# Performance work log

Hardware: AMD Instinct MI355X
Metric: run time of the kernel (lower is better)

Reference implementation:

```python
"""Hybrid bidirectional encoder layer (Hymba-style parallel head groups), applied with shared
weights to two request batches.

Inputs:
  x_prompt (BATCH, SEQ, D_MODEL), x_sample (DEC_BATCH, DEC_SEQ, D_MODEL), plus layer weights
  stacked along a leading DEPTH axis.
Outputs:
  (y_prompt (BATCH, SEQ, D_MODEL), y_sample (DEC_BATCH, DEC_SEQ, D_MODEL))

Per layer:
  h = RMSNorm(x); one combined input projection -> [q | k | v | conformer GLU input]
  group A: windowed (+-128) grouped-query attention, QK-norm, ALiBi, learned per-head sink,
           computed in banded 128-query blocks against 384-key bands
  group B: Conformer conv module: GLU -> depthwise conv (31, centred) -> LayerNorm -> swish
  x += concat(A, B) @ W_out   (W_out rows of group B act as the Conformer final pointwise projection)
  x += W_down( silu(dwconv3(h2 W_gate)) * (h2 W_up) ),  h2 = RMSNorm(x)
"""
import jax, jax.numpy as jnp
from jax import lax
import numpy as np

D_MODEL = 1024
BATCH = 8
SEQ = 2048
DEPTH = 1
DEC_BATCH = 2
DEC_SEQ = 8192

HEAD_DIM = 64
N_HEADS = 8
N_KV_HEADS = 2
ATTN_W = N_HEADS * HEAD_DIM
KV_W = N_KV_HEADS * HEAD_DIM
CONV_W = D_MODEL - ATTN_W
CONV_K = 31
WINDOW = 128
BLOCK = 128
D_FF = 2816
FFN_CONV_K = 3
IN_W = ATTN_W + 2 * KV_W + 2 * CONV_W
NEG_INF = -1e30


def _rms(x, g, eps=1e-6):
    xf = x.astype(jnp.float32)
    y = xf * lax.rsqrt(jnp.mean(xf * xf, axis=-1, keepdims=True) + eps)
    return (y * g.astype(jnp.float32)).astype(x.dtype)


def _layernorm(x, g, b, eps=1e-5):
    xf = x.astype(jnp.float32)
    mu = jnp.mean(xf, axis=-1, keepdims=True)
    var = jnp.mean(jnp.square(xf - mu), axis=-1, keepdims=True)
    y = (xf - mu) * lax.rsqrt(var + eps)
    return (y * g.astype(jnp.float32) + b.astype(jnp.float32)).astype(x.dtype)


def _dwconv(x, w, b):
    K, C = w.shape
    y = lax.conv_general_dilated(
        x, w[:, None, :].astype(x.dtype), window_strides=(1,),
        padding=[(K // 2, K // 2)], dimension_numbers=("NWC", "WIO", "NWC"),
        feature_group_count=C)
    return y + b.astype(x.dtype)


def _alibi_slopes(n):
    return jnp.asarray(np.array([2.0 ** (-8.0 * (h + 1) / n) for h in range(n)], dtype=np.float32))


def _window_attention(q, k, v, sink):
    B, T, H, hd = q.shape
    KVH = k.shape[2]
    G = H // KVH
    nb = T // BLOCK
    qb = q.reshape(B, nb, BLOCK, KVH, G, hd).astype(jnp.float32)

    def band(t):
        tb = t.reshape(B, nb, BLOCK, KVH, hd)
        tp = jnp.pad(tb, ((0, 0), (1, 1), (0, 0), (0, 0), (0, 0)))
        return jnp.concatenate([tp[:, :-2], tp[:, 1:-1], tp[:, 2:]], axis=2)

    kb = band(k).astype(jnp.float32)
    vb = band(v)
    s = jnp.einsum("bnqkgd,bnskd->bnkgqs", qb, kb) * (hd ** -0.5)

    blk = jnp.arange(nb)[:, None]
    qpos = blk * BLOCK + jnp.arange(BLOCK)[None, :]
    kpos = (blk - 1) * BLOCK + jnp.arange(3 * BLOCK)[None, :]
    dist = jnp.abs(qpos[:, :, None] - kpos[:, None, :])
    valid = (dist <= WINDOW) & (kpos[:, None, :] >= 0) & (kpos[:, None, :] < T)
    slopes = _alibi_slopes(H).reshape(KVH, G)
    bias = -slopes[None, :, :, None, None] * dist[:, None, None].astype(jnp.float32)
    s = jnp.where(valid[:, None, None], s + bias[None], NEG_INF)

    sink_col = jnp.broadcast_to(sink.astype(jnp.float32).reshape(1, 1, KVH, G, 1, 1), s.shape[:-1] + (1,))
    p = jax.nn.softmax(jnp.concatenate([s, sink_col], axis=-1), axis=-1)[..., :-1]
    o = jnp.einsum("bnkgqs,bnskd->bnqkgd", p.astype(v.dtype), vb)
    return o.reshape(B, T, H * hd)


def _layer(x, norm1_g, w_in, q_norm_g, k_norm_g, attn_sink, conv_dw_w, conv_dw_b,
           conv_ln_g, conv_ln_b, w_out, norm2_g, ffn_w_gate, ffn_w_up, ffn_dw_w,
           ffn_dw_b, ffn_w_down):
    B, T, _ = x.shape
    h = _rms(x, norm1_g)
    proj = h @ w_in
    q, k, v, c = jnp.split(proj, [ATTN_W, ATTN_W + KV_W, ATTN_W + 2 * KV_W], axis=-1)
    q = _rms(q.reshape(B, T, N_HEADS, HEAD_DIM), q_norm_g)
    k = _rms(k.reshape(B, T, N_KV_HEADS, HEAD_DIM), k_norm_g)
    v = v.reshape(B, T, N_KV_HEADS, HEAD_DIM)
    attn = _window_attention(q, k, v, attn_sink)
    a, gate = jnp.split(c, 2, axis=-1)
    u = a * jax.nn.sigmoid(gate)
    u = _dwconv(u, conv_dw_w, conv_dw_b)
    u = jax.nn.silu(_layernorm(u, conv_ln_g, conv_ln_b))
    x = x + jnp.concatenate([attn, u], axis=-1) @ w_out
    h2 = _rms(x, norm2_g)
    g = jax.nn.silu(_dwconv(h2 @ ffn_w_gate, ffn_dw_w, ffn_dw_b))
    x = x + (g * (h2 @ ffn_w_up)) @ ffn_w_down
    return x


def _trunk(x, norm1_g, w_in, q_norm_g, k_norm_g, attn_sink, conv_dw_w, conv_dw_b,
           conv_ln_g, conv_ln_b, w_out, norm2_g, ffn_w_gate, ffn_w_up, ffn_dw_w,
           ffn_dw_b, ffn_w_down):
    for l in range(DEPTH):
        x = _layer(x, norm1_g[l], w_in[l], q_norm_g[l], k_norm_g[l], attn_sink[l],
                   conv_dw_w[l], conv_dw_b[l], conv_ln_g[l], conv_ln_b[l], w_out[l],
                   norm2_g[l], ffn_w_gate[l], ffn_w_up[l], ffn_dw_w[l], ffn_dw_b[l],
                   ffn_w_down[l])
    return x


def setup_inputs(seed: int = 0) -> dict:
    key = jax.random.key(seed)
    ks = jax.random.split(key, 20)
    f32 = jnp.float32
    nrm = lambda k, shape, s: jax.random.normal(k, shape, dtype=f32) * s
    L = DEPTH
    return {
        "x_prompt": nrm(ks[0], (BATCH, SEQ, D_MODEL), 1.0),
        "x_sample": nrm(ks[1], (DEC_BATCH, DEC_SEQ, D_MODEL), 1.0),
        "norm1_g": 1.0 + nrm(ks[2], (L, D_MODEL), 0.02),
        "w_in": nrm(ks[3], (L, D_MODEL, IN_W), D_MODEL ** -0.5),
        "q_norm_g": 1.0 + nrm(ks[4], (L, HEAD_DIM), 0.02),
        "k_norm_g": 1.0 + nrm(ks[5], (L, HEAD_DIM), 0.02),
        "attn_sink": nrm(ks[6], (L, N_HEADS), 0.5),
        "conv_dw_w": nrm(ks[7], (L, CONV_K, CONV_W), CONV_K ** -0.5),
        "conv_dw_b": nrm(ks[8], (L, CONV_W), 0.02),
        "conv_ln_g": 1.0 + nrm(ks[9], (L, CONV_W), 0.02),
        "conv_ln_b": nrm(ks[10], (L, CONV_W), 0.02),
        "w_out": nrm(ks[11], (L, D_MODEL, D_MODEL), D_MODEL ** -0.5),
        "norm2_g": 1.0 + nrm(ks[12], (L, D_MODEL), 0.02),
        "ffn_w_gate": nrm(ks[13], (L, D_MODEL, D_FF), D_MODEL ** -0.5),
        "ffn_w_up": nrm(ks[14], (L, D_MODEL, D_FF), D_MODEL ** -0.5),
        "ffn_dw_w": nrm(ks[15], (L, FFN_CONV_K, D_FF), FFN_CONV_K ** -0.5),
        "ffn_dw_b": nrm(ks[16], (L, D_FF), 0.02),
        "ffn_w_down": nrm(ks[17], (L, D_FF, D_MODEL), D_FF ** -0.5),
    }


def reference(x_prompt, x_sample, norm1_g, w_in, q_norm_g, k_norm_g, attn_sink, conv_dw_w,
              conv_dw_b, conv_ln_g, conv_ln_b, w_out, norm2_g, ffn_w_gate, ffn_w_up,
              ffn_dw_w, ffn_dw_b, ffn_w_down):
    y_prompt = _trunk(x_prompt, norm1_g, w_in, q_norm_g, k_norm_g, attn_sink, conv_dw_w,
                      conv_dw_b, conv_ln_g, conv_ln_b, w_out, norm2_g, ffn_w_gate, ffn_w_up,
                      ffn_dw_w, ffn_dw_b, ffn_w_down)
    y_sample = _trunk(x_sample, norm1_g, w_in, q_norm_g, k_norm_g, attn_sink, conv_dw_w,
                      conv_dw_b, conv_ln_g, conv_ln_b, w_out, norm2_g, ffn_w_gate, ffn_w_up,
                      ffn_dw_w, ffn_dw_b, ffn_w_down)
    return (y_prompt, y_sample)
```

## Files before the change

kernel.hip:

```cpp
#include <hip/hip_runtime.h>
#include <hip/hip_cooperative_groups.h>
#include <cstdio>
#include <cstdint>
namespace cg = cooperative_groups;
namespace pg8 {
#define PG8_LAS __attribute__((address_space(3)))
typedef unsigned short bf16_t;
typedef short bf16x8 __attribute__((ext_vector_type(8)));
typedef float f32x4 __attribute__((ext_vector_type(4)));
typedef unsigned u32x4 __attribute__((ext_vector_type(4)));
constexpr int BM = 256, BK = 64, HALF = 128, HTB = HALF * BK * 2  , STAGE_BYTES = 8 * HTB, NXCD = 8, WGM = 8;

__host__ __device__ __forceinline__ int lds_byte(int r, int c) { const int st = (r >> 4) * 2 + (c >> 5), rr = r & 15, cc = c & 31, ob = rr * 64 + cc * 2; return st * 1024 + (ob ^ (((ob >> 9) & 1) << 5)); }
__host__ __device__ __forceinline__ void stage_rc(int b, int& R, int& C) { const int st = b / 1024, sb = b % 1024, swz = sb ^ (((sb >> 9) & 1) << 5); R = (st >> 1) * 16 + swz / 64; C = (st & 1) * 32 + (swz % 64) / 2; }
__host__ __device__ __forceinline__ int perm32(int rho) { const int n = rho >> 4, i = rho & 15; return 8 * (i >> 2) + 4 * n + (i & 3); }

struct Unit { int pm, pn; };
struct Gemm { const bf16_t* A; const bf16_t* Bt; int M, N, K; };

struct StaticOrder {
    int nM, nN, nwg, G, c, rep = 1;
    __host__ __device__ void init(int M, int N, int G_, int c_) { nM = M / BM; nN = N / BM; nwg = nM * nN; G = G_; c = c_; }
    __host__ __device__ bool next(int i, Unit& u) const {
        const int rounds = (nwg - c + G - 1) / G; if (i >= rep * rounds) return false; const long L = (long)(i % rounds) * G + c;
        int wgid = (int)L; { const int q = nwg / NXCD, r = nwg % NXCD, xcd = wgid % NXCD, off = wgid / NXCD; wgid = (xcd < r ? xcd * (q + 1) : r * (q + 1) + (xcd - r) * q) + off; }
        const int nig = WGM * nN, gid = wgid / nig, fm = gid * WGM, gsz = (nM - fm) < WGM ? (nM - fm) : WGM;
        u.pm = fm + ((wgid % nig) % gsz); u.pn = (wgid % nig) / gsz; return true;
    }
    __device__ __forceinline__ void a_ready(const Unit&) const {}
    __device__ __forceinline__ void done(const Unit&) const {}
};

__device__ __forceinline__ unsigned cvt_pk_bf16(float lo, float hi) { unsigned r; asm volatile("v_cvt_pk_bf16_f32 %0, %1, %2" : "=v"(r) : "v"(lo), "v"(hi)); return r; }
typedef float f32x2 __attribute__((ext_vector_type(2)));
constexpr int M_TOK = 32768, DM = 1024, M_PROMPT = 16384, T_PROMPT = 2048, T_SAMPLE = 8192, DFF = 2816;
constexpr float LOG2E = 1.4426950408889634f;
constexpr float QSCALE = 0.125f * LOG2E;
__device__ __forceinline__ void seq_bounds(int row, int& s0, int& s1) {
    if (row < M_PROMPT) { s0 = row & ~(T_PROMPT - 1); s1 = s0 + T_PROMPT; }
    else { s0 = M_PROMPT + ((row - M_PROMPT) & ~(T_SAMPLE - 1)); s1 = s0 + T_SAMPLE; }
}
__device__ __forceinline__ float fast_sigmoid(float v) { return __builtin_amdgcn_rcpf(1.0f + __builtin_amdgcn_exp2f(-LOG2E * v)); }
__device__ __forceinline__ float fast_silu(float v) { return v * fast_sigmoid(v); }

struct EpiInProj {
    static constexpr bool PERM = true, AFTER_DRAIN = false;
    bf16_t* Q; bf16_t* Kb; bf16_t* VT; bf16_t* U; const float* gq; const float* gk;
    __device__ __forceinline__ void operator()(f32x4 (&acc)[2][2][4][2], const Unit& u, int wr, int wc, int fr, int fq) const {
        asm volatile("" : "+v"(fr), "+v"(fq));
        const int row0 = u.pm * BM + wr * 64 + fr;
        if (u.pn < 3) {
            const bool isq = u.pn < 2, isk = (u.pn == 2) && (wc < 2);
            if (isq || isk) {
                const float* g = isq ? gq : gk; const float sc = isq ? QSCALE : 1.0f;
                f32x4 gv[2][2];
#pragma unroll
                for (int bj = 0; bj < 2; ++bj)
#pragma unroll
                    for (int n = 0; n < 2; ++n) gv[bj][n] = *(const f32x4*)(g + 32 * bj + 8 * fq + 4 * n) * sc;
                bf16_t* dst = isq ? (Q + (size_t)(u.pn * 4 + wc) * 64) : (Kb + (size_t)wc * 64);
                const int pitch = isq ? 512 : 128;
#pragma unroll
                for (int ai = 0; ai < 2; ++ai)
#pragma unroll
                    for (int m = 0; m < 4; ++m) {
                        float s = 0.f;
#pragma unroll
                        for (int bj = 0; bj < 2; ++bj)
#pragma unroll
                            for (int n = 0; n < 2; ++n) { const f32x4 x = acc[ai][bj][m][n]; s += (x[0] * x[0] + x[1] * x[1]) + (x[2] * x[2] + x[3] * x[3]); }
                        s += __shfl_xor(s, 16); s += __shfl_xor(s, 32);
                        const float rs = __builtin_amdgcn_rsqf(s * (1.0f / 64.0f) + 1e-6f);
                        bf16_t* rowp = dst + (size_t)(row0 + ai * HALF + m * 16) * pitch + 8 * fq;
#pragma unroll
                        for (int bj = 0; bj < 2; ++bj) {
                            const f32x4 v0 = acc[ai][bj][m][0] * rs * gv[bj][0], v1 = acc[ai][bj][m][1] * rs * gv[bj][1];
                            u32x4 w; w.x = cvt_pk_bf16(v0[0], v0[1]); w.y = cvt_pk_bf16(v0[2], v0[3]); w.z = cvt_pk_bf16(v1[0], v1[1]); w.w = cvt_pk_bf16(v1[2], v1[3]);
                            *(u32x4*)(rowp + 32 * bj) = w;
                        }
// ... 5 lines not shown
#pragma unroll
                    for (int m = 0; m < 4; ++m) {
                        const int row = row0 + ai * HALF + m * 16;
#pragma unroll
                        for (int bj = 0; bj < 2; ++bj)
#pragma unroll
                            for (int n = 0; n < 2; ++n) {
                                const f32x4 x = acc[ai][bj][m][n]; const int d0 = 32 * bj + 8 * fq + 4 * n;
                                const unsigned p01 = cvt_pk_bf16(x[0], x[1]), p23 = cvt_pk_bf16(x[2], x[3]);
                                vt[(size_t)(d0 + 0) * M_TOK + row] = (bf16_t)(p01 & 0xffffu); vt[(size_t)(d0 + 1) * M_TOK + row] = (bf16_t)(p01 >> 16);
                                vt[(size_t)(d0 + 2) * M_TOK + row] = (bf16_t)(p23 & 0xffffu); vt[(size_t)(d0 + 3) * M_TOK + row] = (bf16_t)(p23 >> 16);
                            }
                    }
            }
        } else {
            bf16_t* dst = U + (size_t)(u.pn - 3) * 128 + 32 * wc + 8 * fq;
#pragma unroll
            for (int ai = 0; ai < 2; ++ai)
#pragma unroll
                for (int m = 0; m < 4; ++m) {
                    f32x4 o[2];
#pragma unroll
                    for (int n = 0; n < 2; ++n) { const f32x4 a = acc[ai][0][m][n], g = acc[ai][1][m][n];
#pragma unroll
                        for (int j = 0; j < 4; ++j) o[n][j] = a[j] * fast_sigmoid(g[j]); }
                    u32x4 w; w.x = cvt_pk_bf16(o[0][0], o[0][1]); w.y = cvt_pk_bf16(o[0][2], o[0][3]); w.z = cvt_pk_bf16(o[1][0], o[1][1]); w.w = cvt_pk_bf16(o[1][2], o[1][3]);
                    *(u32x4*)(dst + (size_t)(row0 + ai * HALF + m * 16) * 512) = w;
                }
        }
    }
};

struct EpiOutProj {
    static constexpr bool PERM = true, AFTER_DRAIN = false;
    const float* xp; const float* xs; bf16_t* delta; bf16_t* x1b; float* ssq; PG8_LAS float* red;
    __device__ __forceinline__ void operator()(f32x4 (&acc)[2][2][4][2], const Unit& u, int wr, int wc, int fr, int fq) const {
        asm volatile("" : "+v"(fr), "+v"(fq));
        const int row0 = u.pm * BM + wr * 64 + fr, col0 = u.pn * BM + wc * 32 + 8 * fq;
        const float* xb = (u.pm * BM < M_PROMPT) ? xp : (xs - (size_t)M_PROMPT * DM);
#pragma unroll
        for (int ai = 0; ai < 2; ++ai)
#pragma unroll
            for (int m = 0; m < 4; ++m) {
                const int row = row0 + ai * HALF + m * 16; const size_t ro = (size_t)row * DM + col0; float s = 0.f;
#pragma unroll
                for (int bj = 0; bj < 2; ++bj) {
                    const f32x4 a0 = acc[ai][bj][m][0], a1 = acc[ai][bj][m][1];
                    const f32x4 v0 = a0 + *(const f32x4*)(xb + ro + bj * HALF), v1 = a1 + *(const f32x4*)(xb + ro + bj * HALF + 4);
                    s += ((v0[0] * v0[0] + v0[1] * v0[1]) + (v0[2] * v0[2] + v0[3] * v0[3])) + ((v1[0] * v1[0] + v1[1] * v1[1]) + (v1[2] * v1[2] + v1[3] * v1[3]));
                    u32x4 w; w.x = cvt_pk_bf16(a0[0], a0[1]); w.y = cvt_pk_bf16(a0[2], a0[3]); w.z = cvt_pk_bf16(a1[0], a1[1]); w.w = cvt_pk_bf16(a1[2], a1[3]);
                    *(u32x4*)(delta + ro + bj * HALF) = w;
                    u32x4 y; y.x = cvt_pk_bf16(v0[0], v0[1]); y.y = cvt_pk_bf16(v0[2], v0[3]); y.z = cvt_pk_bf16(v1[0], v1[1]); y.w = cvt_pk_bf16(v1[2], v1[3]);
                    *(u32x4*)(x1b + ro + bj * HALF) = y;
                }
                s += __shfl_xor(s, 16); s += __shfl_xor(s, 32);
                if (fq == 0) red[(ai * HALF + wr * 64 + m * 16 + fr) * 4 + wc] = s;
            }
        __syncthreads();
        const int t = threadIdx.x;
        if (t < 256) { const f32x4 v = *(const PG8_LAS f32x4*)(red + t * 4); ssq[(size_t)(u.pm * BM + t) * 4 + u.pn] = (v[0] + v[1]) + (v[2] + v[3]); }
    }
};

struct EpiGateUp {
    static constexpr bool PERM = true, AFTER_DRAIN = false;
    bf16_t* act; float* ge; float* ue; const float* ssq; const float* cw; const float* cb;
    static constexpr int ncols = DFF, chbase = 0;
    __device__ __forceinline__ void operator()(f32x4 (&acc)[2][2][4][2], const Unit& u, int wr, int wc, int fr, int fq) const {
        asm volatile("" : "+v"(fr), "+v"(fq));
        const int lane = fr + 16 * fq;
        const int ch0 = u.pn * 128 + 32 * wc + 8 * fq;
        const int lprev = (lane & 48) | ((fr + 15) & 15), lnext = (lane & 48) | ((fr + 1) & 15);
#pragma unroll
        for (int ai = 0; ai < 2; ++ai) {
            const int crow0 = u.pm * BM + ai * HALF + wr * 64;
            const int chunk = crow0 >> 6;
#pragma unroll
            for (int m = 0; m < 4; ++m) {
                const f32x4 a = *(const f32x4*)(ssq + (size_t)(crow0 + m * 16 + fr) * 4);
                const float t = (a[0] + a[1]) + (a[2] + a[3]);
                const float rstd = __builtin_amdgcn_rsqf(t * (1.0f / 1024.0f) + 1e-6f);
#pragma unroll
                for (int n = 0; n < 2; ++n) { acc[ai][0][m][n] *= rstd; acc[ai][1][m][n] *= rstd; }
            }
            if (fr < 2) {
                float* g = ge + ((size_t)chunk * 4 + fr) * ncols + ch0;
                *(f32x4*)g = acc[ai][0][0][0]; *(f32x4*)(g + 4) = acc[ai][0][0][1];
                if (fr == 0) { float* q = ue + ((size_t)chunk * 2) * ncols + ch0; *(f32x4*)q = acc[ai][1][0][0]; *(f32x4*)(q + 4) = acc[ai][1][0][1]; }
            }
            if (fr >= 14) {
                float* g = ge + ((size_t)chunk * 4 + (fr - 12)) * ncols + ch0;
                *(f32x4*)g = acc[ai][0][3][0]; *(f32x4*)(g + 4) = acc[ai][0][3][1];
                if (fr == 15) { float* q = ue + ((size_t)chunk * 2 + 1) * ncols + ch0; *(f32x4*)q = acc[ai][1][3][0]; *(f32x4*)(q + 4) = acc[ai][1][3][1]; }
            }
        }
#pragma unroll
        for (int n = 0; n < 2; ++n) {
            const int gc = chbase + ch0 + 4 * n;
            const f32x4 w0 = *(const f32x4*)(cw + gc), w1 = *(const f32x4*)(cw + DFF + gc), w2 = *(const f32x4*)(cw + 2 * DFF + gc), bb = *(const f32x4*)(cb + gc);
#pragma unroll
            for (int ai = 0; ai < 2; ++ai) {
                const int crow0 = u.pm * BM + ai * HALF + wr * 64;
                float o[4][4];
#pragma unroll
                for (int j = 0; j < 4; ++j) {
                    float R[4], L[4];
#pragma unroll
                    for (int m = 0; m < 4; ++m) { R[m] = __shfl(acc[ai][0][m][n][j], lprev); L[m] = __shfl(acc[ai][0][m][n][j], lnext); }
#pragma unroll
                    for (int m = 0; m < 4; ++m) {
                        const float pv = (m > 0 && fr == 0) ? R[m > 0 ? m - 1 : 0] : R[m];
                        const float nx = (m < 3 && fr == 15) ? L[m < 3 ? m + 1 : 3] : L[m];
                        const float cv = bb[j] + w0[j] * pv + w1[j] * acc[ai][0][m][n][j] + w2[j] * nx;
                        o[m][j] = fast_silu(cv) * acc[ai][1][m][n][j];
                    }
                }
#pragma unroll
                for (int m = 0; m < 4; ++m) {
                    const bool edge = (m == 0 && fr == 0) || (m == 3 && fr == 15);
                    if (!edge) { uint2 w; w.x = cvt_pk_bf16(o[m][0], o[m][1]); w.y = cvt_pk_bf16(o[m][2], o[m][3]);
                        *(uint2*)(act + (size_t)(crow0 + m * 16 + fr) * ncols + ch0 + 4 * n) = w; }
                }
                __builtin_amdgcn_sched_barrier(0);
            }
        }
    }
};

struct EpiDown {
    static constexpr bool PERM = true, AFTER_DRAIN = false;
    const float* xp; const float* xs; const bf16_t* delta; float* out;
    __device__ __forceinline__ void operator()(f32x4 (&acc)[2][2][4][2], const Unit& u, int wr, int wc, int fr, int fq) const {
        asm volatile("" : "+v"(fr), "+v"(fq));
        const int row0 = u.pm * BM + wr * 64 + fr, col0 = u.pn * BM + wc * 32 + 8 * fq;
        const float* xb = (u.pm * BM < M_PROMPT) ? xp : (xs - (size_t)M_PROMPT * DM);
#pragma unroll
        for (int ai = 0; ai < 2; ++ai)
#pragma unroll
            for (int m = 0; m < 4; ++m) { const size_t ro = (size_t)(row0 + ai * HALF + m * 16) * DM + col0;
#pragma unroll
                for (int bj = 0; bj < 2; ++bj) {
                    const u32x4 d = *(const u32x4*)(delta + ro + bj * HALF);
                    const f32x4 x0 = *(const f32x4*)(xb + ro + bj * HALF), x1 = *(const f32x4*)(xb + ro + bj * HALF + 4);
                    f32x4 d0, d1;
                    d0[0] = __uint_as_float(d.x << 16); d0[1] = __uint_as_float(d.x & 0xffff0000u); d0[2] = __uint_as_float(d.y << 16); d0[3] = __uint_as_float(d.y & 0xffff0000u);
                    d1[0] = __uint_as_float(d.z << 16); d1[1] = __uint_as_float(d.z & 0xffff0000u); d1[2] = __uint_as_float(d.w << 16); d1[3] = __uint_as_float(d.w & 0xffff0000u);
                    *(f32x4*)(out + ro + bj * HALF) = (x0 + d0) + acc[ai][bj][m][0];
                    *(f32x4*)(out + ro + bj * HALF + 4) = (x1 + d1) + acc[ai][bj][m][1];
                } }
    }
};
template <class Epi, class Sched, bool ALIGN_EPI = false, bool SP2 = false>
__device__ __forceinline__ void gemm_phase(PG8_LAS unsigned char* lds, const Gemm g, const Sched& S, const Epi& E) {
    const int tid = threadIdx.x, wid = __builtin_amdgcn_readfirstlane(tid >> 6), lane = tid & 63, wr = wid >> 2, wc = wid & 3, fr = lane & 15, fq = lane >> 4;
    const int K = g.K, nt = K / BK;
    unsigned voffA[2], voffB[2];
#pragma unroll
    for (int i = 0; i < 2; ++i) { int R, C; stage_rc(tid * 16 + i * 8192, R, C); const int Rb = Epi::PERM ? ((R & ~31) + perm32(R & 31)) : R;
        voffA[i] = (unsigned)(R * K + C) * 2u; voffB[i] = (unsigned)(Rb * K + C) * 2u; }
    const size_t kstep = (size_t)(BK * 2);
    const size_t hstep = (size_t)HALF * K * 2;
    const size_t tstep = 2 * hstep;
    const unsigned ldsw = (unsigned)wid * 1024u;
    const int aoff = lds_byte(wr * 64 + fr, fq * 8), boff = lds_byte(wc * 32 + fr, fq * 8);
#define PG8_SA(b, h) (((b) * 2 + (h)) * HTB)
#define PG8_SB(b, h) ((4 + (b) * 2 + (h)) * HTB)
#define PG8_STAGE(bufoff, gbase, voff) do { _Pragma("unroll") for (int _i = 0; _i < 2; ++_i) \
        __builtin_amdgcn_global_load_lds((const unsigned*)((const char*)(gbase) + (voff)[_i]), (PG8_LAS unsigned*)(lds + (bufoff) + ldsw + _i * 8192), 16, 0, 0); } while (0)
#define PG8_LDA(dst, b, h) do { _Pragma("unroll") for (int m = 0; m < 4; ++m) _Pragma("unroll") for (int k = 0; k < 2; ++k) dst[m][k] = *(const PG8_LAS bf16x8*)(lds + PG8_SA(b, h) + aoff + m * 2048 + k * 1024); } while (0)
#define PG8_LDB(dst, b, h) do { _Pragma("unroll") for (int n = 0; n < 2; ++n) _Pragma("unroll") for (int k = 0; k < 2; ++k) dst[n][k] = *(const PG8_LAS bf16x8*)(lds + PG8_SB(b, h) + boff + n * 2048 + k * 1024); } while (0)
#define PG8_MMA(ai, bj, At, Bt) do { __builtin_amdgcn_s_setprio(1); _Pragma("unroll") for (int m = 0; m < 4; ++m) _Pragma("unroll") for (int n = 0; n < 2; ++n) _Pragma("unroll") for (int k = 0; k < 2; ++k) \
        acc[ai][bj][m][n] = __builtin_amdgcn_mfma_f32_16x16x32_bf16(Bt[n][k], At[m][k], acc[ai][bj][m][n], 0, 0, 0); __builtin_amdgcn_s_setprio(0); } while (0)
#define PG8_WAIT_V(n) asm volatile("s_waitcnt vmcnt(" #n ")" ::: "memory")
#define PG8_WAIT_L(n) asm volatile("s_waitcnt lgkmcnt(" #n ")" ::: "memory")
#define PG8_BAR __builtin_amdgcn_s_barrier()
#define PG8_SCHED __builtin_amdgcn_sched_barrier(0)
    Unit cur, nxt; int ui = 0;
    if (!S.next(0, cur)) return;
    f32x4 acc[2][2][4][2];
#pragma unroll
    for (int a = 0; a < 2; ++a)
#pragma unroll
        for (int b = 0; b < 2; ++b)
#pragma unroll
            for (int m = 0; m < 4; ++m)
#pragma unroll
                for (int n = 0; n < 2; ++n) acc[a][b][m][n] = (f32x4){0.f, 0.f, 0.f, 0.f};
    bf16x8 At[4][2], B0[2][2], B1[2][2];
    const char* cA = (const char*)g.A + (size_t)cur.pm * tstep; const char* cB = (const char*)g.Bt + (size_t)cur.pn * tstep;
    S.a_ready(cur);
    if constexpr (SP2) {
        PG8_STAGE(PG8_SB(0, 0), cB, voffB); PG8_STAGE(PG8_SB(0, 1), cB + hstep, voffB); PG8_STAGE(PG8_SA(0, 0), cA, voffA); PG8_STAGE(PG8_SA(0, 1), cA + hstep, voffA);
        if (wr == 1) PG8_BAR;
        PG8_WAIT_V(2); PG8_BAR;
        PG8_STAGE(PG8_SB(1, 0), cB + kstep, voffB); PG8_STAGE(PG8_SA(1, 0), cA + kstep, voffA); PG8_STAGE(PG8_SB(1, 1), cB + hstep + kstep, voffB);
        PG8_WAIT_V(6); PG8_BAR;
    } else {
        PG8_STAGE(PG8_SB(0, 0), cB, voffB); PG8_STAGE(PG8_SA(0, 0), cA, voffA); PG8_STAGE(PG8_SB(0, 1), cB + hstep, voffB); PG8_STAGE(PG8_SA(0, 1), cA + hstep, voffA);
        if (wr == 1) PG8_BAR;
        PG8_WAIT_V(4); PG8_BAR;
        PG8_STAGE(PG8_SB(1, 0), cB + kstep, voffB); PG8_STAGE(PG8_SA(1, 0), cA + kstep, voffA); PG8_STAGE(PG8_SB(1, 1), cB + hstep + kstep, voffB);
        PG8_WAIT_V(6); PG8_BAR;
    }
    for (;;) {
        const bool has_next = S.next(ui + 1, nxt);
        const char* nA = has_next ? (const char*)g.A + (size_t)nxt.pm * tstep : cA; const char* nB = has_next ? (const char*)g.Bt + (size_t)nxt.pn * tstep : cB;
        for (int t = 0; t < nt; t += 2) {
            const bool last = (t == nt - 2);
            const char* a1 = cA + (size_t)(t + 1) * kstep;
            const char* a2 = last ? nA : cA + (size_t)(t + 2) * kstep; const char* b2 = last ? nB : cB + (size_t)(t + 2) * kstep;
            const char* a3 = a2 + kstep; const char* b3 = b2 + kstep;
            if (last && has_next) S.a_ready(nxt);
            if constexpr (SP2) {
            PG8_LDB(B0, 0, 0); PG8_LDB(B1, 0, 1); PG8_SCHED; PG8_LDA(At, 0, 0); PG8_STAGE(PG8_SA(1, 1), a1 + hstep, voffA);
            PG8_WAIT_V(8); PG8_WAIT_L(0); PG8_BAR; PG8_MMA(0, 0, At, B0); PG8_MMA(0, 1, At, B1); PG8_BAR; PG8_SCHED;
            PG8_LDA(At, 0, 1); PG8_STAGE(PG8_SB(0, 0), b2, voffB); PG8_STAGE(PG8_SB(0, 1), b2 + hstep, voffB); PG8_STAGE(PG8_SA(0, 0), a2, voffA);
            PG8_WAIT_V(8); PG8_WAIT_L(0); PG8_BAR; PG8_MMA(1, 0, At, B0); PG8_MMA(1, 1, At, B1); PG8_BAR; PG8_SCHED;
            PG8_LDB(B0, 1, 0); PG8_LDB(B1, 1, 1); PG8_SCHED; PG8_LDA(At, 1, 0); PG8_STAGE(PG8_SA(0, 1), a2 + hstep, voffA);
            PG8_WAIT_V(8); PG8_WAIT_L(0); PG8_BAR; PG8_MMA(0, 0, At, B0); PG8_MMA(0, 1, At, B1); PG8_BAR; PG8_SCHED;
            PG8_LDA(At, 1, 1); PG8_STAGE(PG8_SB(1, 0), b3, voffB); PG8_STAGE(PG8_SB(1, 1), b3 + hstep, voffB); PG8_STAGE(PG8_SA(1, 0), a3, voffA);
            PG8_WAIT_V(8); PG8_WAIT_L(0); PG8_BAR; PG8_MMA(1, 0, At, B0); PG8_MMA(1, 1, At, B1); PG8_BAR; PG8_SCHED;
            } else {
            PG8_LDB(B0, 0, 0); PG8_SCHED; PG8_LDA(At, 0, 0); PG8_STAGE(PG8_SA(1, 1), a1 + hstep, voffA);
            PG8_WAIT_L(8); PG8_BAR; PG8_WAIT_L(0); PG8_MMA(0, 0, At, B0); PG8_BAR; PG8_SCHED;
            PG8_LDB(B1, 0, 1); PG8_STAGE(PG8_SB(0, 0), b2, voffB);
            PG8_BAR; PG8_WAIT_L(0); PG8_MMA(0, 1, At, B1); PG8_BAR;
            PG8_LDA(At, 0, 1); PG8_STAGE(PG8_SA(0, 0), a2, voffA);
            PG8_BAR; PG8_WAIT_L(0); PG8_MMA(1, 0, At, B0); PG8_BAR; PG8_SCHED;
            PG8_STAGE(PG8_SB(0, 1), b2 + hstep, voffB);
            PG8_WAIT_V(6); PG8_BAR; PG8_MMA(1, 1, At, B1); PG8_BAR;
            PG8_LDB(B0, 1, 0); PG8_SCHED; PG8_LDA(At, 1, 0); PG8_STAGE(PG8_SA(0, 1), a2 + hstep, voffA);
            PG8_WAIT_L(8); PG8_BAR; PG8_WAIT_L(0); PG8_MMA(0, 0, At, B0); PG8_BAR; PG8_SCHED;
            PG8_LDB(B1, 1, 1); PG8_STAGE(PG8_SB(1, 0), b3, voffB);
            PG8_BAR; PG8_WAIT_L(0); PG8_MMA(0, 1, At, B1); PG8_BAR;
            PG8_LDA(At, 1, 1); PG8_STAGE(PG8_SA(1, 0), a3, voffA);
            PG8_BAR; PG8_WAIT_L(0); PG8_MMA(1, 0, At, B0); PG8_BAR; PG8_SCHED;
            PG8_STAGE(PG8_SB(1, 1), b3 + hstep, voffB);
            PG8_WAIT_V(6); PG8_BAR; PG8_MMA(1, 1, At, B1); PG8_BAR;
            }
        }
        if constexpr (ALIGN_EPI) { if (wr == 0) PG8_BAR; }
        if constexpr (!Epi::AFTER_DRAIN) { E(acc, cur, wr, wc, fr, fq); S.done(cur); }
        if (!has_next) break;
#pragma unroll
        for (int a = 0; a < 2; ++a)
#pragma unroll
            for (int b = 0; b < 2; ++b)
#pragma unroll
                for (int m = 0; m < 4; ++m)
#pragma unroll
                    for (int n = 0; n < 2; ++n) acc[a][b][m][n] = (f32x4){0.f, 0.f, 0.f, 0.f};
        cur = nxt; cA = nA; cB = nB; ++ui;
        if constexpr (ALIGN_EPI) { if (wr == 1) PG8_BAR; }
    }
    PG8_WAIT_V(0);
    if constexpr (!ALIGN_EPI) { if (wr == 0) PG8_BAR; }
    PG8_BAR;
    if constexpr (Epi::AFTER_DRAIN) { E.fused(acc, cur, wr, wc, fr, fq, lds, wid, lane); S.done(cur); }
#undef PG8_SA
#undef PG8_SB
#undef PG8_STAGE
#undef PG8_LDA
#undef PG8_LDB
#undef PG8_MMA
#undef PG8_WAIT_V
#undef PG8_WAIT_L
#undef PG8_BAR
#undef PG8_SCHED
}
}
#define LAS __attribute__((address_space(3)))
typedef unsigned short bf16;
typedef unsigned v4u __attribute__((ext_vector_type(4)));
typedef unsigned v2u __attribute__((ext_vector_type(2)));
typedef float f32x4 __attribute__((ext_vector_type(4)));
typedef float f32x16 __attribute__((ext_vector_type(16)));
typedef short bf16x8 __attribute__((ext_vector_type(8)));
typedef short s16x4 __attribute__((ext_vector_type(4)));
using pg8::cvt_pk_bf16; using pg8::M_TOK; using pg8::DM; using pg8::M_PROMPT; using pg8::DFF; using pg8::LOG2E; using pg8::seq_bounds; using pg8::fast_silu; using pg8::fast_sigmoid;
constexpr int NWAVES = 8, NTHR = 512;
constexpr int LDS_BYTES = 147456;
constexpr size_t MiB = 1u << 20;
constexpr size_t WS_WIN = 0, WS_WO = 4 * MiB, WS_WD = 6 * MiB, WS_SSQ = 12 * MiB, WS_BAR = 12 * MiB + 512 * 1024, BAR_BYTES = 16384;
constexpr size_t WS_H = 16 * MiB;
constexpr size_t WS_Q = 80 * MiB, WS_K = 112 * MiB, WS_VT = 120 * MiB, WS_U = 128 * MiB;
// ... 79 lines not shown
    }
    for (int c = tid; c < 64 * 48; c += NTHR) {
        const int d = c / 48, part = c % 48, i = part * 8;
        if (i >= vlo && i < vhi) { const v4u v = *(const v4u*)(VT + (size_t)(kvh * 64 + d) * M_TOK + band0 + i);
            LAS v2u* p = (LAS v2u*)(lds + LDS_VOFF + d * VP + part * 16); p[0] = (v2u){v.x, v.y}; p[1] = (v2u){v.z, v.w}; }
    }
    __syncthreads();
    const int hl = wave >> 1, head = kvh * 4 + hl, r = lane & 31, h = lane >> 5;
    const float slope2 = LOG2E * __builtin_amdgcn_exp2f(-(float)(head + 1));
    const float sink = A.attn_sink[head];
    const float m2 = LOG2E * fmaxf(bound, sink), sinkterm = __builtin_amdgcn_exp2f(LOG2E * sink - m2);
#pragma unroll 1
    for (int qs = 0; qs < 2; ++qs) {
        const int qt = 128 + 64 * (wave & 1) + 32 * qs;
        const bf16* qrow = Q + (size_t)(band0 + qt + r) * 512 + head * 64 + 8 * h;
        bf16x8 qf[4];
#pragma unroll
        for (int kk = 0; kk < 4; ++kk) qf[kk] = *(const bf16x8*)(qrow + 16 * kk);
        f32x16 O0, O1;
#pragma unroll
        for (int i = 0; i < 16; ++i) { O0[i] = 0.f; O1[i] = 0.f; }
        float lsum = 0.f;
        const int kb_lo = max(qt - 128, vlo), kb_hi = min(qt + 160, vhi);
#pragma unroll 1
        for (int kb = kb_lo; kb < kb_hi; kb += 32) {
            f32x16 S;
#pragma unroll
            for (int i = 0; i < 16; ++i) S[i] = -m2;
            const LAS unsigned char* kp = lds + LDS_KOFF + (kb + r) * KP + h * 16;
#pragma unroll
            for (int kk = 0; kk < 4; ++kk) { const bf16x8 kf = *(const LAS bf16x8*)(kp + kk * 32); S = __builtin_amdgcn_mfma_f32_32x32x16_bf16(kf, qf[kk], S, 0, 0, 0); }
            const float dbase = (float)(qt + r - kb - 4 * h);
            float p[16];
#pragma unroll
            for (int i = 0; i < 16; ++i) {
                const float d = dbase - (float)((i & 3) + 8 * (i >> 2));
                const float t = S[i] - slope2 * fabsf(d);
                const float e = __builtin_amdgcn_exp2f(t);
                p[i] = (fabsf(d) <= 128.0f) ? e : 0.f; lsum += p[i];
            }
#pragma unroll
            for (int s = 0; s < 2; ++s) {
                v4u pk; pk.x = cvt_pk_bf16(p[8 * s], p[8 * s + 1]); pk.y = cvt_pk_bf16(p[8 * s + 2], p[8 * s + 3]); pk.z = cvt_pk_bf16(p[8 * s + 4], p[8 * s + 5]); pk.w = cvt_pk_bf16(p[8 * s + 6], p[8 * s + 7]);
                const bf16x8 ps = __builtin_bit_cast(bf16x8, pk);
                const LAS unsigned char* vp = lds + LDS_VOFF + r * VP + (kb + 16 * s + 4 * h) * 2;
                { const s16x4 lo = *(const LAS s16x4*)(vp), hi = *(const LAS s16x4*)(vp + 16);
                  const bf16x8 vf = __builtin_shufflevector(lo, hi, 0, 1, 2, 3, 4, 5, 6, 7); O0 = __builtin_amdgcn_mfma_f32_32x32x16_bf16(vf, ps, O0, 0, 0, 0); }
                { const s16x4 lo = *(const LAS s16x4*)(vp + 32 * VP), hi = *(const LAS s16x4*)(vp + 32 * VP + 16);
                  const bf16x8 vf = __builtin_shufflevector(lo, hi, 0, 1, 2, 3, 4, 5, 6, 7); O1 = __builtin_amdgcn_mfma_f32_32x32x16_bf16(vf, ps, O1, 0, 0, 0); }
            }
        }
        const float l = lsum + __shfl_xor(lsum, 32);
        const float inv = 1.0f / (l + sinkterm);
        bf16* orow = MIX + (size_t)(band0 + qt + r) * DM + head * 64 + 4 * h;
#pragma unroll
        for (int g = 0; g < 4; ++g) {
            uint2 w; w.x = cvt_pk_bf16(O0[4 * g] * inv, O0[4 * g + 1] * inv); w.y = cvt_pk_bf16(O0[4 * g + 2] * inv, O0[4 * g + 3] * inv); *(uint2*)(orow + 8 * g) = w;
            uint2 x; x.x = cvt_pk_bf16(O1[4 * g] * inv, O1[4 * g + 1] * inv); x.y = cvt_pk_bf16(O1[4 * g + 2] * inv, O1[4 * g + 3] * inv); *(uint2*)(orow + 32 + 8 * g) = x;
        }
    }
    __syncthreads();
}

constexpr int LDS_ST = 96 * 1024;
__device__ __forceinline__ void conv_item(const Args& A, LAS unsigned char* lds, int item, int tid, int wave, int lane, const float (&w)[31][2], float2 bias, float2 lg, float2 lb) {
    const bf16* U = (const bf16*)(A.ws + WS_U); bf16* MIX = (bf16*)(A.ws + WS_H);
    const int t0 = item * 64; int s0, s1; seq_bounds(t0, s0, s1);
    for (int c = tid; c < 94 * 64; c += NTHR) {
        const int i = c >> 6, part = c & 63, tok = t0 - 15 + i;
        v4u v = {0u, 0u, 0u, 0u};
        if (tok >= s0 && tok < s1) v = *(const v4u*)(U + (size_t)tok * 512 + part * 8);
        *(LAS v4u*)(lds + i * 1024 + part * 16) = v;
    }
    const int cp = tid & 255, tgb = tid >> 8;
    __syncthreads();
    LAS float* ST = (LAS float*)(lds + LDS_ST);
#pragma unroll 1
    for (int it = 0; it < 4; ++it) {
        const int tg = tgb + 2 * it;
        float res[8][2];
#pragma unroll
        for (int t = 0; t < 8; ++t) { res[t][0] = bias.x; res[t][1] = bias.y; }
        const LAS unsigned* xp = (const LAS unsigned*)(lds + (8 * tg) * 1024 + cp * 4);
#pragma unroll
        for (int c8 = 0; c8 < 5; ++c8) {
            unsigned xr[8];
#pragma unroll
            for (int q = 0; q < 8; ++q) { const int ii = 8 * c8 + q; if (ii < 38) xr[q] = xp[ii * 256]; }
            __builtin_amdgcn_sched_barrier(0);
#pragma unroll
            for (int q = 0; q < 8; ++q) { const int ii = 8 * c8 + q; if (ii < 38) {
                const float x0 = __uint_as_float(xr[q] << 16), x1 = __uint_as_float(xr[q] & 0xffff0000u);
#pragma unroll
                for (int t = 0; t < 8; ++t) { const int j = ii - t; if (j >= 0 && j <= 30) { res[t][0] += w[j][0] * x0; res[t][1] += w[j][1] * x1; } } } }
            __builtin_amdgcn_sched_barrier(0);
        }
#pragma unroll
        for (int t = 0; t < 8; ++t) {
            const float a0 = res[t][0], a1 = res[t][1];
            const float s1v = wave_sum(a0 + a1), s2v = wave_sum(a0 * a0 + a1 * a1);
            if (lane == 0) { ST[((8 * tg + t) * 4 + (wave & 3)) * 2] = s1v; ST[((8 * tg + t) * 4 + (wave & 3)) * 2 + 1] = s2v; }
        }
        __syncthreads();
#pragma unroll
        for (int t = 0; t < 8; ++t) {
            const LAS f32x4* sp = (const LAS f32x4*)(ST + (8 * tg + t) * 8); const f32x4 a = sp[0], b = sp[1];
            const float mean = ((a[0] + a[2]) + (b[0] + b[2])) * (1.0f / 512.0f), ex2 = ((a[1] + a[3]) + (b[1] + b[3])) * (1.0f / 512.0f);
            const float rstd = __builtin_amdgcn_rsqf(fmaxf(ex2 - mean * mean, 0.f) + 1e-5f);
            const float y0 = (res[t][0] - mean) * rstd * lg.x + lb.x, y1 = (res[t][1] - mean) * rstd * lg.y + lb.y;
            *(unsigned*)(MIX + (size_t)(t0 + 8 * tg + t) * DM + 512 + 2 * cp) = cvt_pk_bf16(fast_silu(y0), fast_silu(y1));
        }
    }
    __syncthreads();
}

__device__ __forceinline__ void fix_edges(const Args& A, int gtid, int gthreads) {
    constexpr int ncols = DFF, chbase = 0;
    const float* ge = (const float*)((unsigned char*)A.out + DO_GE); const float* ue = (const float*)((unsigned char*)A.out + DO_UE); bf16* act = (bf16*)(A.ws + WS_ACT);
    const int ng = ncols >> 2, total = 512 * 2 * ng;
    for (int idx = gtid; idx < total; idx += gthreads) {
        const int cg4 = idx % ng, rw = idx / ng, which = rw & 1, chunk = rw >> 1, col = 4 * cg4;
        const int row = 64 * chunk + (which ? 63 : 0); int s0, s1; seq_bounds(row, s0, s1);
        const f32x4 zero = {0.f, 0.f, 0.f, 0.f};
        f32x4 pv, cur, nx, up;
        if (which == 0) { pv = (row == s0) ? zero : *(const f32x4*)(ge + ((size_t)(chunk - 1) * 4 + 3) * ncols + col); cur = *(const f32x4*)(ge + ((size_t)chunk * 4 + 0) * ncols + col); nx = *(const f32x4*)(ge + ((size_t)chunk * 4 + 1) * ncols + col); up = *(const f32x4*)(ue + ((size_t)chunk * 2) * ncols + col); }
        else { pv = *(const f32x4*)(ge + ((size_t)chunk * 4 + 2) * ncols + col); cur = *(const f32x4*)(ge + ((size_t)chunk * 4 + 3) * ncols + col); nx = (row + 1 == s1) ? zero : *(const f32x4*)(ge + ((size_t)(chunk + 1) * 4 + 0) * ncols + col); up = *(const f32x4*)(ue + ((size_t)chunk * 2 + 1) * ncols + col); }
        const int gc = chbase + col;
        const f32x4 w0 = *(const f32x4*)(A.ffn_dw_w + gc), w1 = *(const f32x4*)(A.ffn_dw_w + DFF + gc), w2 = *(const f32x4*)(A.ffn_dw_w + 2 * DFF + gc), bb = *(const f32x4*)(A.ffn_dw_b + gc);
        float o[4];
#pragma unroll
        for (int j = 0; j < 4; ++j) { const float cv = bb[j] + w0[j] * pv[j] + w1[j] * cur[j] + w2[j] * nx[j]; o[j] = fast_silu(cv) * up[j]; }
        uint2 w; w.x = cvt_pk_bf16(o[0], o[1]); w.y = cvt_pk_bf16(o[2], o[3]);
        *(uint2*)(act + (size_t)row * ncols + col) = w;
    }
}

#define XB_TMO      128
#define XB_XCNT(j)  (256  + 64 * (j))
#define XB_XSUB(j)  (1280 + 64 * (j))
#define XB_XGEN(j)  (2304 + 64 * (j))
#define XB_TOP      3328
#define XB_TOPGEN   3392
#define XCD_BAR_WORDS 3456
// ... 70 lines not shown
    if (tid < 4) xb_st[tid] = 0u;
    __syncthreads();
    const XcdBarrier xbar = xcd_barrier_post((unsigned*)(ws + WS_BAR), xb_st);
    if (lo > 1000) grid.sync();
#ifndef PMASK
#define PMASK 0x7f
#endif
#define IN(k) (((PMASK >> (k)) & 1) && lo <= (k) && (k) < hi)
#ifndef REPMASK
#define REPMASK 0
#endif
#ifndef XSYNC
#define XSYNC 0
#endif
#define REPS(k) (((REPMASK >> (k)) & 1) ? 2 : 1)
#define SEAM(k) do { if (IN(k) && IN((k) + 1)) { xcd_barrier(xbar); if ((k) == 0) for (int xs_ = 0; xs_ < XSYNC; ++xs_) xcd_barrier(xbar); } } while (0)
    if (IN(0)) for (int rep = 0; rep < REPS(0); ++rep) phase0(A, lds, gw, NGW, wave, lane);
    SEAM(0);
    if (IN(1)) {
        pg8::Gemm g{(const pg8::bf16_t*)(ws + WS_H), (const pg8::bf16_t*)(ws + WS_WIN), M_TOK, 1792, 1024}; pg8::StaticOrder S; S.init(M_TOK, 1792, G, bx); S.rep = REPS(1);
        pg8::EpiInProj E{(pg8::bf16_t*)(ws + WS_Q), (pg8::bf16_t*)(ws + WS_K), (pg8::bf16_t*)(ws + WS_VT), (pg8::bf16_t*)(ws + WS_U), A.q_norm_g, A.k_norm_g};
        pg8::gemm_phase<pg8::EpiInProj, pg8::StaticOrder, true, true>(lds, g, S, E);
    }
    SEAM(1);
    if (IN(2)) {
        const float gqm = wave_max(fabsf(A.q_norm_g[lane])), gkm = wave_max(fabsf(A.k_norm_g[lane]));
        const float bound = 8.0f * gqm * gkm;
#ifndef NO_ATTN
        for (int it = bx; it < 512 * REPS(2); it += G) attn_item(A, lds, it & 511, tid, wave, lane, bound);
#endif
#ifndef NO_CONV
        {
            const int cp = tid & 255;
            float w[31][2];
#pragma unroll
            for (int j = 0; j < 31; ++j) { const float2 t = *(const float2*)(A.conv_dw_w + j * 512 + 2 * cp); w[j][0] = t.x; w[j][1] = t.y; }
            const float2 bias = *(const float2*)(A.conv_dw_b + 2 * cp), lg = *(const float2*)(A.conv_ln_g + 2 * cp), lb = *(const float2*)(A.conv_ln_b + 2 * cp);
#pragma unroll 1
            for (int it = bx; it < 512 * REPS(2); it += G) conv_item(A, lds, it & 511, tid, wave, lane, w, bias, lg, lb);
        }
#endif
    }
    SEAM(2);
    if (IN(3)) {
        pg8::Gemm g{(const pg8::bf16_t*)(ws + WS_H), (const pg8::bf16_t*)(ws + WS_WO), M_TOK, 1024, 1024}; pg8::StaticOrder S; S.init(M_TOK, 1024, G, bx); S.rep = REPS(3);
        pg8::EpiOutProj E{A.xp, A.xs, (pg8::bf16_t*)(ws + WS_DELTA), (pg8::bf16_t*)(dob + DO_X1B), (float*)(ws + WS_SSQ), (LAS float*)(lds + 131072)};
        pg8::gemm_phase<pg8::EpiOutProj, pg8::StaticOrder, true, true>(lds, g, S, E);
    }
    SEAM(3);
    if (IN(4)) {
        pg8::Gemm g{(const pg8::bf16_t*)(dob + DO_X1B), (const pg8::bf16_t*)(dob + DO_WGU), M_TOK, 2 * DFF, 1024}; pg8::StaticOrder S; S.init(M_TOK, 2 * DFF, G, bx); S.rep = REPS(4);
        pg8::EpiGateUp E{(pg8::bf16_t*)(ws + WS_ACT), (float*)(dob + DO_GE), (float*)(dob + DO_UE), (const float*)(ws + WS_SSQ), A.ffn_dw_w, A.ffn_dw_b};
        pg8::gemm_phase<pg8::EpiGateUp, pg8::StaticOrder, true, true>(lds, g, S, E);
    }
    SEAM(4);
    if (IN(5)) for (int rep = 0; rep < REPS(5); ++rep) fix_edges(A, bx * NTHR + tid, G * NTHR);
    SEAM(5);
    if (IN(6)) {
        pg8::Gemm g{(const pg8::bf16_t*)(ws + WS_ACT), (const pg8::bf16_t*)(ws + WS_WD), M_TOK, 1024, DFF}; pg8::StaticOrder S; S.init(M_TOK, 1024, G, bx);
        pg8::EpiDown E{A.xp, A.xs, (const pg8::bf16_t*)(ws + WS_DELTA), A.out};
        pg8::gemm_phase<pg8::EpiDown, pg8::StaticOrder, true, true>(lds, g, S, E);
    }
#undef IN
#undef SEAM
}

#ifndef N_LAUNCH_PER_PHASE
#define N_LAUNCH_PER_PHASE 0
#endif
extern "C" void kernel_launch(void* const* d_in, const int* in_sizes, int n_in, void* d_out, int out_size, void* d_ws, size_t ws_size, hipStream_t stream) {
    static int grid = 0;
    if (grid == 0) {
        if (n_in != 18 || out_size != M_TOK * DM || ws_size < WS_END) { fprintf(stderr, "kernel_launch: unexpected shapes (n_in %d out %d ws %zu)\n", n_in, out_size, ws_size); grid = -1; return; }
        int dev = 0, cus = 0, per_cu = 0;
        hipGetDevice(&dev); hipDeviceGetAttribute(&cus, hipDeviceAttributeMultiprocessorCount, dev);
        if (hipFuncSetAttribute((const void*)hymba_fwd, hipFuncAttributeMaxDynamicSharedMemorySize, LDS_BYTES) != hipSuccess) { fprintf(stderr, "kernel_launch: hipFuncSetAttribute failed\n"); grid = -1; return; }
        if (hipOccupancyMaxActiveBlocksPerMultiprocessor(&per_cu, (const void*)hymba_fwd, NTHR, LDS_BYTES) != hipSuccess || per_cu < 1) { fprintf(stderr, "kernel_launch: occupancy query says %d\n", per_cu); per_cu = 1; }
        (void)hipGetLastError();
        grid = cus * 1;
    }
    if (grid < 0) return;
    if (hipMemsetAsync((char*)d_ws + WS_BAR, 0, BAR_BYTES, stream) != hipSuccess) { fprintf(stderr, "kernel_launch: memset failed\n"); return; }
    Args a{};
    const float** slots = (const float**)&a;
    for (int i = 0; i < 18; ++i) slots[i] = (const float*)d_in[i];
    a.out = (float*)d_out; a.ws = (unsigned char*)d_ws;
#if N_LAUNCH_PER_PHASE
    for (int p = 0; p < 7; ++p) { a.ph_lo = p; a.ph_hi = p + 1; hipLaunchKernelGGL(hymba_fwd, dim3(grid), dim3(NTHR), LDS_BYTES, stream, a); }
#else
    a.ph_lo = 0; a.ph_hi = 7;
    void* args[] = {&a};
    hipError_t e = hipLaunchCooperativeKernel((const void*)hymba_fwd, dim3(grid), dim3(NTHR), args, LDS_BYTES, stream);
// ... 4 lines not shown
```

Before: 960.0 us.

## Vectorize conv, async LDS loads, specialize attention mask, add disabled epilogue prefetch

The depthwise-conv item now uses packed f32x2 math, direct global-to-LDS loads for its input tile, and a transpose-style butterfly shuffle that reduces 16 LayerNorm partial sums in one pass instead of 16 separate wave reductions. Attention skips the window-mask select on interior key blocks and applies it only on the two edge bands. Epilogue prefetch hooks for the residual and delta inputs are added to the GEMM loop but set off (PREFETCH=false). Repetition macros are generalized for timing experiments.

```diff
diff --git a/kernel.hip b/kernel.hip
--- a/kernel.hip
+++ b/kernel.hip
@@ -44,7 +44,7 @@
 __device__ __forceinline__ float fast_silu(float v) { return v * fast_sigmoid(v); }
 
 struct EpiInProj {
-    static constexpr bool PERM = true, AFTER_DRAIN = false;
+    static constexpr bool PERM = true, AFTER_DRAIN = false, PREFETCH = false;
     bf16_t* Q; bf16_t* Kb; bf16_t* VT; bf16_t* U; const float* gq; const float* gk;
     __device__ __forceinline__ void operator()(f32x4 (&acc)[2][2][4][2], const Unit& u, int wr, int wc, int fr, int fq) const {
         asm volatile("" : "+v"(fr), "+v"(fq));
@@ -116,7 +116,13 @@
 };
 
 struct EpiOutProj {
-    static constexpr bool PERM = true, AFTER_DRAIN = false;
+    static constexpr bool PERM = true, AFTER_DRAIN = false, PREFETCH = false;
+    __device__ __forceinline__ void prefetch(const Unit& u, PG8_LAS unsigned char* lds) const {
+        const int t = threadIdx.x; const float* xb = (u.pm * BM < M_PROMPT) ? xp : (xs - (size_t)M_PROMPT * DM);
+        PG8_LAS unsigned* dummy = (PG8_LAS unsigned*)(lds + 131072 + 4096 + (t >> 6) * 256);
+#pragma unroll
+        for (int i = 0; i < 4; ++i) { const int L = t + 512 * i; __builtin_amdgcn_global_load_lds((const unsigned*)(xb + (size_t)(u.pm * BM + (L >> 3)) * DM + u.pn * BM + (L & 7) * 32), dummy, 4, 0, 0); }
+    }
     const float* xp; const float* xs; bf16_t* delta; bf16_t* x1b; float* ssq; PG8_LAS float* red;
     __device__ __forceinline__ void operator()(f32x4 (&acc)[2][2][4][2], const Unit& u, int wr, int wc, int fr, int fq) const {
         asm volatile("" : "+v"(fr), "+v"(fq));
@@ -147,7 +153,7 @@
 };
 
 struct EpiGateUp {
-    static constexpr bool PERM = true, AFTER_DRAIN = false;
+    static constexpr bool PERM = true, AFTER_DRAIN = false, PREFETCH = false;
     bf16_t* act; float* ge; float* ue; const float* ssq; const float* cw; const float* cb;
     static constexpr int ncols = DFF, chbase = 0;
     __device__ __forceinline__ void operator()(f32x4 (&acc)[2][2][4][2], const Unit& u, int wr, int wc, int fr, int fq) const {
@@ -212,7 +218,15 @@
 };
 
 struct EpiDown {
-    static constexpr bool PERM = true, AFTER_DRAIN = false;
+    static constexpr bool PERM = true, AFTER_DRAIN = false, PREFETCH = false;
+    __device__ __forceinline__ void prefetch(const Unit& u, PG8_LAS unsigned char* lds) const {
+        const int t = threadIdx.x; const float* xb = (u.pm * BM < M_PROMPT) ? xp : (xs - (size_t)M_PROMPT * DM);
+        PG8_LAS unsigned* dummy = (PG8_LAS unsigned*)(lds + 131072 + 4096 + (t >> 6) * 256);
+#pragma unroll
+        for (int i = 0; i < 4; ++i) { const int L = t + 512 * i; __builtin_amdgcn_global_load_lds((const unsigned*)(xb + (size_t)(u.pm * BM + (L >> 3)) * DM + u.pn * BM + (L & 7) * 32), dummy, 4, 0, 0); }
+#pragma unroll
+        for (int i = 0; i < 2; ++i) { const int L = t + 512 * i; __builtin_amdgcn_global_load_lds((const unsigned*)(delta + (size_t)(u.pm * BM + (L >> 2)) * DM + u.pn * BM + (L & 3) * 64), dummy, 4, 0, 0); }
+    }
     const float* xp; const float* xs; const bf16_t* delta; float* out;
     __device__ __forceinline__ void operator()(f32x4 (&acc)[2][2][4][2], const Unit& u, int wr, int wc, int fr, int fq) const {
         asm volatile("" : "+v"(fr), "+v"(fq));
@@ -273,6 +287,7 @@
     bf16x8 At[4][2], B0[2][2], B1[2][2];
     const char* cA = (const char*)g.A + (size_t)cur.pm * tstep; const char* cB = (const char*)g.Bt + (size_t)cur.pn * tstep;
     S.a_ready(cur);
+    if constexpr (Epi::PREFETCH) E.prefetch(cur, lds);
     if constexpr (SP2) {
         PG8_STAGE(PG8_SB(0, 0), cB, voffB); PG8_STAGE(PG8_SB(0, 1), cB + hstep, voffB); PG8_STAGE(PG8_SA(0, 0), cA, voffA); PG8_STAGE(PG8_SA(0, 1), cA + hstep, voffA);
         if (wr == 1) PG8_BAR;
@@ -335,6 +350,7 @@
 #pragma unroll
                     for (int n = 0; n < 2; ++n) acc[a][b][m][n] = (f32x4){0.f, 0.f, 0.f, 0.f};
         cur = nxt; cA = nA; cB = nB; ++ui;
+        if constexpr (Epi::PREFETCH) E.prefetch(cur, lds);
         if constexpr (ALIGN_EPI) { if (wr == 1) PG8_BAR; }
     }
     PG8_WAIT_V(0);
@@ -480,12 +496,19 @@
             for (int kk = 0; kk < 4; ++kk) { const bf16x8 kf = *(const LAS bf16x8*)(kp + kk * 32); S = __builtin_amdgcn_mfma_f32_32x32x16_bf16(kf, qf[kk], S, 0, 0, 0); }
             const float dbase = (float)(qt + r - kb - 4 * h);
             float p[16];
-#pragma unroll
-            for (int i = 0; i < 16; ++i) {
-                const float d = dbase - (float)((i & 3) + 8 * (i >> 2));
-                const float t = S[i] - slope2 * fabsf(d);
-                const float e = __builtin_amdgcn_exp2f(t);
-                p[i] = (fabsf(d) <= 128.0f) ? e : 0.f; lsum += p[i];
+            if (kb == qt - 128 || kb == qt + 128) {
+#pragma unroll
+                for (int i = 0; i < 16; ++i) {
+                    const float d = dbase - (float)((i & 3) + 8 * (i >> 2));
+                    const float e = __builtin_amdgcn_exp2f(S[i] - slope2 * fabsf(d));
+                    p[i] = (fabsf(d) <= 128.0f) ? e : 0.f; lsum += p[i];
+                }
+            } else {
+#pragma unroll
+                for (int i = 0; i < 16; ++i) {
+                    const float d = dbase - (float)((i & 3) + 8 * (i >> 2));
+                    p[i] = __builtin_amdgcn_exp2f(S[i] - slope2 * fabsf(d)); lsum += p[i];
+                }
             }
 #pragma unroll
             for (int s = 0; s < 2; ++s) {
@@ -511,24 +534,25 @@
 }
 
 constexpr int LDS_ST = 96 * 1024;
-__device__ __forceinline__ void conv_item(const Args& A, LAS unsigned char* lds, int item, int tid, int wave, int lane, const float (&w)[31][2], float2 bias, float2 lg, float2 lb) {
+typedef float f32x2 __attribute__((ext_vector_type(2)));
+__device__ __forceinline__ void conv_item(const Args& A, LAS unsigned char* lds, int item, int tid, int wave, int lane, const f32x2 (&w)[31], f32x2 bias, f32x2 lg, f32x2 lb) {
     const bf16* U = (const bf16*)(A.ws + WS_U); bf16* MIX = (bf16*)(A.ws + WS_H);
     const int t0 = item * 64; int s0, s1; seq_bounds(t0, s0, s1);
-    for (int c = tid; c < 94 * 64; c += NTHR) {
-        const int i = c >> 6, part = c & 63, tok = t0 - 15 + i;
-        v4u v = {0u, 0u, 0u, 0u};
-        if (tok >= s0 && tok < s1) v = *(const v4u*)(U + (size_t)tok * 512 + part * 8);
-        *(LAS v4u*)(lds + i * 1024 + part * 16) = v;
+    for (int i = wave; i < 94; i += NWAVES) {
+        const int tok = t0 - 15 + i;
+        if (tok >= s0 && tok < s1) __builtin_amdgcn_global_load_lds((const unsigned*)(U + (size_t)tok * 512 + lane * 8), (LAS unsigned*)(lds + i * 1024), 16, 0, 0);
+        else *(LAS v4u*)(lds + i * 1024 + lane * 16) = (v4u){0u, 0u, 0u, 0u};
     }
     const int cp = tid & 255, tgb = tid >> 8;
+    asm volatile("s_waitcnt vmcnt(0)" ::: "memory");
     __syncthreads();
     LAS float* ST = (LAS float*)(lds + LDS_ST);
 #pragma unroll 1
     for (int it = 0; it < 4; ++it) {
         const int tg = tgb + 2 * it;
-        float res[8][2];
-#pragma unroll
-        for (int t = 0; t < 8; ++t) { res[t][0] = bias.x; res[t][1] = bias.y; }
+        f32x2 res[8];
+#pragma unroll
+        for (int t = 0; t < 8; ++t) res[t] = bias;
         const LAS unsigned* xp = (const LAS unsigned*)(lds + (8 * tg) * 1024 + cp * 4);
 #pragma unroll
         for (int c8 = 0; c8 < 5; ++c8) {
@@ -538,25 +562,32 @@
             __builtin_amdgcn_sched_barrier(0);
 #pragma unroll
             for (int q = 0; q < 8; ++q) { const int ii = 8 * c8 + q; if (ii < 38) {
-                const float x0 = __uint_as_float(xr[q] << 16), x1 = __uint_as_float(xr[q] & 0xffff0000u);
-#pragma unroll
-                for (int t = 0; t < 8; ++t) { const int j = ii - t; if (j >= 0 && j <= 30) { res[t][0] += w[j][0] * x0; res[t][1] += w[j][1] * x1; } } } }
+                const f32x2 x2 = {__uint_as_float(xr[q] << 16), __uint_as_float(xr[q] & 0xffff0000u)};
+#pragma unroll
+                for (int t = 0; t < 8; ++t) { const int j = ii - t; if (j >= 0 && j <= 30) res[t] += w[j] * x2; } } }
             __builtin_amdgcn_sched_barrier(0);
         }
-#pragma unroll
-        for (int t = 0; t < 8; ++t) {
-            const float a0 = res[t][0], a1 = res[t][1];
-            const float s1v = wave_sum(a0 + a1), s2v = wave_sum(a0 * a0 + a1 * a1);
-            if (lane == 0) { ST[((8 * tg + t) * 4 + (wave & 3)) * 2] = s1v; ST[((8 * tg + t) * 4 + (wave & 3)) * 2 + 1] = s2v; }
-        }
+        float v[16];
+#pragma unroll
+        for (int t = 0; t < 8; ++t) { v[2 * t] = res[t].x + res[t].y; v[2 * t + 1] = res[t].x * res[t].x + res[t].y * res[t].y; }
+#pragma unroll
+        for (int i = 0; i < 8; ++i) { const bool up = lane & 32; const float send = up ? v[i] : v[i + 8], keep = up ? v[i + 8] : v[i]; v[i] = keep + __shfl_xor(send, 32); }
+#pragma unroll
+        for (int i = 0; i < 4; ++i) { const bool up = lane & 16; const float send = up ? v[i] : v[i + 4], keep = up ? v[i + 4] : v[i]; v[i] = keep + __shfl_xor(send, 16); }
+#pragma unroll
+        for (int i = 0; i < 2; ++i) { const bool up = lane & 8; const float send = up ? v[i] : v[i + 2], keep = up ? v[i + 2] : v[i]; v[i] = keep + __shfl_xor(send, 8); }
+        { const bool up = lane & 4; const float send = up ? v[0] : v[1], keep = up ? v[1] : v[0]; v[0] = keep + __shfl_xor(send, 4); }
+        v[0] += __shfl_xor(v[0], 2); v[0] += __shfl_xor(v[0], 1);
+        if ((lane & 3) == 0) { const int idx = ((lane >> 5) & 1) * 8 + ((lane >> 4) & 1) * 4 + ((lane >> 3) & 1) * 2 + ((lane >> 2) & 1);
+            ST[((8 * tg + (idx >> 1)) * 4 + (wave & 3)) * 2 + (idx & 1)] = v[0]; }
         __syncthreads();
 #pragma unroll
         for (int t = 0; t < 8; ++t) {
             const LAS f32x4* sp = (const LAS f32x4*)(ST + (8 * tg + t) * 8); const f32x4 a = sp[0], b = sp[1];
             const float mean = ((a[0] + a[2]) + (b[0] + b[2])) * (1.0f / 512.0f), ex2 = ((a[1] + a[3]) + (b[1] + b[3])) * (1.0f / 512.0f);
             const float rstd = __builtin_amdgcn_rsqf(fmaxf(ex2 - mean * mean, 0.f) + 1e-5f);
-            const float y0 = (res[t][0] - mean) * rstd * lg.x + lb.x, y1 = (res[t][1] - mean) * rstd * lg.y + lb.y;
-            *(unsigned*)(MIX + (size_t)(t0 + 8 * tg + t) * DM + 512 + 2 * cp) = cvt_pk_bf16(fast_silu(y0), fast_silu(y1));
+            const f32x2 y = (res[t] - mean) * rstd * lg + lb;
+            *(unsigned*)(MIX + (size_t)(t0 + 8 * tg + t) * DM + 512 + 2 * cp) = cvt_pk_bf16(fast_silu(y.x), fast_silu(y.y));
         }
     }
     __syncthreads();
@@ -693,12 +724,13 @@
 #ifndef NO_CONV
         {
             const int cp = tid & 255;
-            float w[31][2];
-#pragma unroll
-            for (int j = 0; j < 31; ++j) { const float2 t = *(const float2*)(A.conv_dw_w + j * 512 + 2 * cp); w[j][0] = t.x; w[j][1] = t.y; }
-            const float2 bias = *(const float2*)(A.conv_dw_b + 2 * cp), lg = *(const float2*)(A.conv_ln_g + 2 * cp), lb = *(const float2*)(A.conv_ln_b + 2 * cp);
+            f32x2 w[31];
+#pragma unroll
+            for (int j = 0; j < 31; ++j) { const float2 t = *(const float2*)(A.conv_dw_w + j * 512 + 2 * cp); w[j] = (f32x2){t.x, t.y}; }
+            const float2 b_ = *(const float2*)(A.conv_dw_b + 2 * cp), g_ = *(const float2*)(A.conv_ln_g + 2 * cp), l_ = *(const float2*)(A.conv_ln_b + 2 * cp);
+            const f32x2 bias = {b_.x, b_.y}, lg = {g_.x, g_.y}, lb = {l_.x, l_.y};
 #pragma unroll 1
-            for (int it = bx; it < 512 * REPS(2); it += G) conv_item(A, lds, it & 511, tid, wave, lane, w, bias, lg, lb);
+            for (int it = bx; it < 512 * REPS(7); it += G) conv_item(A, lds, it & 511, tid, wave, lane, w, bias, lg, lb);
         }
 #endif
     }
@@ -718,7 +750,7 @@
     if (IN(5)) for (int rep = 0; rep < REPS(5); ++rep) fix_edges(A, bx * NTHR + tid, G * NTHR);
     SEAM(5);
     if (IN(6)) {
-        pg8::Gemm g{(const pg8::bf16_t*)(ws + WS_ACT), (const pg8::bf16_t*)(ws + WS_WD), M_TOK, 1024, DFF}; pg8::StaticOrder S; S.init(M_TOK, 1024, G, bx);
+        pg8::Gemm g{(const pg8::bf16_t*)(ws + WS_ACT), (const pg8::bf16_t*)(ws + WS_WD), M_TOK, 1024, DFF}; pg8::StaticOrder S; S.init(M_TOK, 1024, G, bx); S.rep = REPS(6);
         pg8::EpiDown E{A.xp, A.xs, (const pg8::bf16_t*)(ws + WS_DELTA), A.out};
         pg8::gemm_phase<pg8::EpiDown, pg8::StaticOrder, true, true>(lds, g, S, E);
     }
```

Measured after the change: 939.7 us. 2.1% less time.
